# Kernel tuning notes

Hardware: AMD Instinct MI355X
Metric: run time of the kernel (lower is better)

Reference implementation:

```python
"""Hybrid streaming-encoder block: parallel differential-attention and mLSTM branches read the same
RMS-normalised input through one combined input projection. Each branch is projected to D_MODEL,
the two are merged by per-channel sigmoid gates computed from the input, and one output projection
follows. Then come a squared-ReLU MLP, a gated per-layer input embedding and a final RMSNorm.
All mixing is chunk-causal (CHUNK = 64 frames).

Inputs:  x (BATCH, SEQ, D_MODEL) float32, p (DEPTH, BATCH, SEQ, 256) float32, plus per-layer
         weights stacked on a leading DEPTH axis.
Output:  (BATCH, SEQ, D_MODEL).
"""
import math
import jax, jax.numpy as jnp
from jax import lax
import numpy as np

D_MODEL = 2048
BATCH = 8
SEQ = 2048
DEPTH = 1

CHUNK = 64
Q_BLOCK = 128
EPS = 1e-6
MIX_WIDTH = D_MODEL
DA_HEADS = 8
DA_V_DIM = (MIX_WIDTH // 2) // DA_HEADS
DA_QK_DIM = DA_V_DIM // 2
DA_WIDTH = DA_HEADS * DA_V_DIM
DA_QK_WIDTH = DA_HEADS * 2 * DA_QK_DIM
ML_HEADS = 4
ML_HEAD_DIM = (MIX_WIDTH // 2) // ML_HEADS
ML_WIDTH = ML_HEADS * ML_HEAD_DIM
CONV_K = 4
D_FF = 4 * D_MODEL
PLE_DIM = 256
SPLIT_SIZES = (DA_QK_WIDTH, DA_QK_WIDTH, DA_WIDTH,
               ML_WIDTH, ML_WIDTH, ML_WIDTH, ML_WIDTH, ML_HEADS, ML_HEADS,
               D_MODEL, D_MODEL)
IN_COLS = sum(SPLIT_SIZES)
NEG_INF = -1e30


def rmsnorm(x, g):
    xf = x.astype(jnp.float32)
    y = xf * lax.rsqrt(jnp.mean(xf * xf, axis=-1, keepdims=True) + EPS)
    return (y * g.astype(jnp.float32)).astype(x.dtype)


def diff_attention(q, k, v, lam_q1, lam_k1, lam_q2, lam_k2, sub_g, lambda_init):
    """Differential attention, NoPE, block-causal chunk mask, swept over 128-query blocks.
    q, k: (B, S, DA_QK_WIDTH); v: (B, S, DA_WIDTH) -> (B, S, DA_WIDTH)."""
    bsz, seq = q.shape[0], q.shape[1]
    qf = q.astype(jnp.float32).reshape(bsz, seq, DA_HEADS, 2, DA_QK_DIM) * (DA_QK_DIM ** -0.5)
    kf = k.astype(jnp.float32).reshape(bsz, seq, DA_HEADS, 2, DA_QK_DIM)
    vf = v.astype(jnp.float32).reshape(bsz, seq, DA_HEADS, DA_V_DIM)
    f32 = jnp.float32
    lam = (jnp.exp(jnp.sum(lam_q1.astype(f32) * lam_k1.astype(f32)))
           - jnp.exp(jnp.sum(lam_q2.astype(f32) * lam_k2.astype(f32))) + lambda_init)
    outs = []
    for blk in range(seq // Q_BLOCK):
        q0 = blk * Q_BLOCK
        k_end = q0 + Q_BLOCK
        s = jnp.einsum('bqhmd,bkhmd->bhmqk', qf[:, q0:k_end], kf[:, :k_end])
        mask = (np.arange(k_end)[None, :] // CHUNK) <= (np.arange(q0, k_end)[:, None] // CHUNK)
        a = jax.nn.softmax(jnp.where(mask, s, NEG_INF), axis=-1)
        w = a[:, :, 0] - lam * a[:, :, 1]
        outs.append(jnp.einsum('bhqk,bkhd->bqhd', w, vf[:, :k_end]))
    o = jnp.concatenate(outs, axis=1)
    o = rmsnorm(o, sub_g) * (1.0 - lambda_init)
    return o.reshape(bsz, seq, DA_WIDTH).astype(q.dtype)


def causal_conv_silu(x, w, b):
    """Depthwise causal (left-padded) conv over time, then SiLU. x (B,S,C), w (CONV_K,C), b (C,)."""
    seq = x.shape[1]
    xp = jnp.pad(x, ((0, 0), (CONV_K - 1, 0), (0, 0)))
    y = b + sum(xp[:, j:j + seq] * w[j] for j in range(CONV_K))
    return jax.nn.silu(y)


def _to_chunks(t):
    """(B, S, H, ...) -> (NC, B, H, CHUNK, ...)."""
    bsz, seq, h = t.shape[0], t.shape[1], t.shape[2]
    t = jnp.swapaxes(t, 1, 2).reshape(bsz, h, seq // CHUNK, CHUNK, *t.shape[3:])
    return jnp.moveaxis(t, 2, 0)


def mlstm_chunkwise(q, k, v, log_i, log_f):
    """Stabilised mLSTM in chunkwise-parallel form.
    q, k, v: (B,S,H,d) float32; log_i (exponential input gate, log space), log_f (log sigmoid forget): (B,S,H).
    Returns h: (B,S,H,d)."""
    bsz, seq, nh, d = q.shape
    qc = _to_chunks(q * (d ** -0.5))
    kc = _to_chunks(k)
    vc = _to_chunks(v)
    ic = _to_chunks(log_i)
    bc = jnp.cumsum(_to_chunks(log_f), axis=-1)
    causal = np.tril(np.ones((CHUNK, CHUNK), dtype=bool))

    def step(carry, xs):
        c_prev, n_prev, m_prev = carry
        q_c, k_c, v_c, i_c, b_c = xs
        dlog = b_c[..., :, None] - b_c[..., None, :] + i_c[..., None, :]
        dlog = jnp.where(causal, dlog, NEG_INF)
        inter_log = b_c + m_prev[..., None]
        m_t = jnp.maximum(inter_log, jnp.max(dlog, axis=-1))
        dmat = jnp.exp(dlog - m_t[..., None])
        inter_w = jnp.exp(inter_log - m_t)
        s = jnp.einsum('bhld,bhsd->bhls', q_c, k_c) * dmat
        num = (jnp.einsum('bhls,bhsd->bhld', s, v_c)
               + inter_w[..., None] * jnp.einsum('bhld,bhde->bhle', q_c, c_prev))
        den = jnp.sum(s, axis=-1) + inter_w * jnp.einsum('bhld,bhd->bhl', q_c, n_prev)
        h_out = num / jnp.maximum(jnp.abs(den), jnp.exp(-m_t))[..., None]
        b_last = b_c[..., -1]
        upd_log = b_last[..., None] - b_c + i_c
        m_new = jnp.maximum(b_last + m_prev, jnp.max(upd_log, axis=-1))
        w_s = jnp.exp(upd_log - m_new[..., None])
        decay = jnp.exp(b_last + m_prev - m_new)
        c_new = decay[..., None, None] * c_prev + jnp.einsum('bhs,bhsd,bhse->bhde', w_s, k_c, v_c)
        n_new = decay[..., None] * n_prev + jnp.einsum('bhs,bhsd->bhd', w_s, k_c)
        return (c_new, n_new, m_new), h_out

    init = (jnp.zeros((bsz, nh, d, d), jnp.float32),
            jnp.zeros((bsz, nh, d), jnp.float32),
            jnp.zeros((bsz, nh), jnp.float32))
    _, hs = lax.scan(step, init, (qc, kc, vc, ic, bc))
    return jnp.transpose(hs, (1, 0, 3, 2, 4)).reshape(bsz, seq, nh, d)


def setup_inputs(seed: int = 0) -> dict:
    key = jax.random.key(seed)
    ks = jax.random.split(key, 24)
    f32 = jnp.float32

    def nrm(k, shape, scale):
        return jax.random.normal(k, shape, f32) * scale

    def gain(k, shape):
        return 1.0 + 0.05 * jax.random.normal(k, shape, f32)

    return {
        'x': nrm(ks[0], (BATCH, SEQ, D_MODEL), 1.0),
        'p': nrm(ks[1], (DEPTH, BATCH, SEQ, PLE_DIM), 1.0),
        'g_mix': gain(ks[2], (DEPTH, D_MODEL)),
        'w_in': nrm(ks[3], (DEPTH, D_MODEL, IN_COLS), D_MODEL ** -0.5),
        'conv_w': nrm(ks[4], (DEPTH, CONV_K, 2 * ML_WIDTH), CONV_K ** -0.5),
        'conv_b': nrm(ks[5], (DEPTH, 2 * ML_WIDTH), 0.02),
        'b_i': nrm(ks[6], (DEPTH, ML_HEADS), 0.1) - 1.0,
        'b_f': nrm(ks[7], (DEPTH, ML_HEADS), 0.5) + 3.0,
        'lam_q1': nrm(ks[8], (DEPTH, DA_QK_DIM), 0.1),
        'lam_k1': nrm(ks[9], (DEPTH, DA_QK_DIM), 0.1),
        'lam_q2': nrm(ks[10], (DEPTH, DA_QK_DIM), 0.1),
        'lam_k2': nrm(ks[11], (DEPTH, DA_QK_DIM), 0.1),
        'da_sub_g': gain(ks[12], (DEPTH, DA_V_DIM)),
        'ml_norm_g': gain(ks[13], (DEPTH, ML_WIDTH)),
        'w_pa': nrm(ks[14], (DEPTH, DA_WIDTH, D_MODEL), DA_WIDTH ** -0.5),
        'w_pb': nrm(ks[15], (DEPTH, ML_WIDTH, D_MODEL), ML_WIDTH ** -0.5),
        'w_o': nrm(ks[16], (DEPTH, D_MODEL, D_MODEL), D_MODEL ** -0.5),
        'g_mlp': gain(ks[17], (DEPTH, D_MODEL)),
        'w_up': nrm(ks[18], (DEPTH, D_MODEL, D_FF), D_MODEL ** -0.5),
        'w_down': nrm(ks[19], (DEPTH, D_FF, D_MODEL), D_FF ** -0.5),
        'g_ple': gain(ks[20], (DEPTH, D_MODEL)),
        'w_ple_gate': nrm(ks[21], (DEPTH, D_MODEL, D_MODEL), D_MODEL ** -0.5),
        'w_ple_proj': nrm(ks[22], (DEPTH, PLE_DIM, D_MODEL), PLE_DIM ** -0.5),
        'g_final': gain(ks[23], (D_MODEL,)),
    }


def reference(x, p, g_mix, w_in, conv_w, conv_b, b_i, b_f, lam_q1, lam_k1, lam_q2, lam_k2,
              da_sub_g, ml_norm_g, w_pa, w_pb, w_o, g_mlp, w_up, w_down, g_ple, w_ple_gate,
              w_ple_proj, g_final):
    bsz, seq, _ = x.shape
    f32 = jnp.float32
    split_at = np.cumsum(SPLIT_SIZES)[:-1].tolist()
    ml_shape = (bsz, seq, ML_HEADS, ML_HEAD_DIM)
    for i in range(DEPTH):
        lambda_init = 0.8 - 0.6 * math.exp(-0.3 * i)
        h = rmsnorm(x, g_mix[i])
        (a_q, a_k, a_v, m_q, m_k, m_v, m_o, m_i, m_f, gate_a, gate_b) = jnp.split(
            h @ w_in[i], split_at, axis=-1)
        y_a = diff_attention(a_q, a_k, a_v, lam_q1[i], lam_k1[i], lam_q2[i], lam_k2[i],
                             da_sub_g[i], lambda_init)
        qk = causal_conv_silu(jnp.concatenate([m_q, m_k], axis=-1), conv_w[i], conv_b[i])
        m_q, m_k = jnp.split(qk, 2, axis=-1)
        log_i = (m_i + b_i[i]).astype(f32)
        log_f = jax.nn.log_sigmoid((m_f + b_f[i]).astype(f32))
        hm = mlstm_chunkwise(m_q.astype(f32).reshape(ml_shape), m_k.astype(f32).reshape(ml_shape),
                             m_v.astype(f32).reshape(ml_shape), log_i, log_f)
        hm = rmsnorm(hm, ml_norm_g[i].reshape(ML_HEADS, ML_HEAD_DIM)).reshape(bsz, seq, ML_WIDTH)
        y_b = (jax.nn.sigmoid(m_o.astype(f32)) * hm).astype(x.dtype)
        merged = (jax.nn.sigmoid(gate_a) * (y_a @ w_pa[i])
                  + jax.nn.sigmoid(gate_b) * (y_b @ w_pb[i]))
        x = x + merged @ w_o[i]
        u = rmsnorm(x, g_mlp[i]) @ w_up[i]
        x = x + jnp.square(jax.nn.relu(u)) @ w_down[i]
        ple_gate = jax.nn.sigmoid(rmsnorm(x, g_ple[i]) @ w_ple_gate[i])
        x = x + ple_gate * (p[i] @ w_ple_proj[i])
    return rmsnorm(x, g_final)
```

## Files before the change

### kernel.hip

```cpp
#include <hip/hip_runtime.h>
#include <hip/hip_cooperative_groups.h>
#include <cstdio>
#include <cstdint>
namespace cg = cooperative_groups;
namespace pg8 {
#define PG8_LAS __attribute__((address_space(3)))
typedef unsigned short bf16_t;
typedef short bf16x8 __attribute__((ext_vector_type(8)));
typedef float f32x4 __attribute__((ext_vector_type(4)));
typedef unsigned u32x4 __attribute__((ext_vector_type(4)));
constexpr int BM = 256, BK = 64, HALF = 128, HTB = HALF * BK * 2  , STAGE_BYTES = 8 * HTB, NXCD = 8, WGM = 8;

__host__ __device__ __forceinline__ int lds_byte(int r, int c) { const int st = (r >> 4) * 2 + (c >> 5), rr = r & 15, cc = c & 31, ob = rr * 64 + cc * 2; return st * 1024 + (ob ^ (((ob >> 9) & 1) << 5)); }
__host__ __device__ __forceinline__ void stage_rc(int b, int& R, int& C) { const int st = b / 1024, sb = b % 1024, swz = sb ^ (((sb >> 9) & 1) << 5); R = (st >> 1) * 16 + swz / 64; C = (st & 1) * 32 + (swz % 64) / 2; }
__host__ __device__ __forceinline__ int perm32(int rho) { const int n = rho >> 4, i = rho & 15; return 8 * (i >> 2) + 4 * n + (i & 3); }

struct Unit { int pm, pn; };
struct Gemm { const bf16_t* A; const bf16_t* Bt; int M, N, K; };

struct StaticOrder {
    int nM, nN, nwg, G, c;
    __host__ __device__ void init(int M, int N, int G_, int c_) { nM = M / BM; nN = N / BM; nwg = nM * nN; G = G_; c = c_; }
    __host__ __device__ bool next(int i, Unit& u) const {
        const long L = (long)i * G + c; if (L >= nwg) return false;
// ... 290 lines not shown
#undef PG8_SCHED
}
}

#ifndef PG8_SP2
#define PG8_SP2 true
#endif
#ifndef PG8_ALIGN
#define PG8_ALIGN true
#endif
#ifndef REPEAT_PHASE
#define REPEAT_PHASE -1
#endif
#define NREP(k) ((k) == REPEAT_PHASE ? 2 : 1)
#ifndef EXTRA_PHASE
#define EXTRA_PHASE -1
#endif
#ifndef PG8_ALIGN_HEAVY
#define PG8_ALIGN_HEAVY true
#endif
#ifndef MK_N_LAUNCHES
#define MK_N_LAUNCHES 1
#endif
#define LAS __attribute__((address_space(3)))
using pg8::bf16_t; using pg8::bf16x8; using pg8::f32x4; using pg8::u32x4; using pg8::u32x2; using pg8::pkbf; using pg8::bflo; using pg8::bfhi; using pg8::sigm; using pg8::RMS_EPS;
typedef float f32x16 __attribute__((ext_vector_type(16)));
#define MFMA32(a, b, c) __builtin_amdgcn_mfma_f32_32x32x16_bf16((a), (b), (c), 0, 0, 0)
#define MFMA16(a, b, c) __builtin_amdgcn_mfma_f32_16x16x32_bf16((a), (b), (c), 0, 0, 0)

constexpr int T = 16384, DM = 2048, DFF = 8192, INC = 11272, NPH = 11;
constexpr size_t MiB = (size_t)1 << 20;
constexpr size_t WS_MISC = 0, WS_QF = 224 * MiB, WS_KF = 256 * MiB, WS_VTF = 288 * MiB, WS_MVT = 320 * MiB, WS_MERGED = 352 * MiB;
constexpr size_t WS_WIN = 416 * MiB, WS_WVT = 452 * MiB, WS_WPA = 460 * MiB, WS_WPB = 464 * MiB, WS_WO = 468 * MiB, WS_WPG = 476 * MiB, WS_WPP = 484 * MiB, WS_PB = 485 * MiB;
constexpr size_t WS_GATES = 493 * MiB, WS_SS = 494 * MiB, WS_CTL = 496 * MiB, CTL_BYTES = 16384, WS_END = 497 * MiB;
constexpr int LDS_XB = 147392;
constexpr size_t WS_ACT = 0, WS_PP = 0, WS_XB = 256 * MiB, WS_WUP = 320 * MiB, WS_WDOWN = 416 * MiB;
constexpr size_t DO_H = 0, DO_YA = 0, DO_YB = 32 * MiB, DO_HRAW = 64 * MiB, DO_KCT = 96 * MiB;
constexpr size_t WS_QC = 352 * MiB, WS_KC = 384 * MiB;
constexpr int LDS_BYTES = 147456;

__device__ __forceinline__ float wave_sum(float v) {
#pragma unroll
    for (int o = 1; o < 64; o <<= 1) v += __shfl_xor(v, o);
    return v;
}
#define LDS_WAIT() asm volatile("s_waitcnt lgkmcnt(0)" ::: "memory")

__device__ __forceinline__ void transpose_item(const float* W, int ldw, int K, int srccol, const float* gain, bf16_t* WT, int n0, int k0, LAS float* scr, int lane) {
#pragma unroll 8
    for (int i = 0; i < 32; ++i) { const int kk = 2 * i + (lane >> 5); float v = W[(size_t)(k0 + kk) * ldw + srccol + (lane & 31)]; if (gain) v *= gain[k0 + kk]; scr[kk * 33 + (lane & 31)] = v; }
    LDS_WAIT();
    const int c = lane & 7;
#pragma unroll
    for (int j = 0; j < 4; ++j) { const int n = (lane >> 3) + 8 * j; const LAS float* s = scr + (8 * c) * 33 + n;
        u32x4 o; o.x = pkbf(s[0 * 33], s[1 * 33]); o.y = pkbf(s[2 * 33], s[3 * 33]); o.z = pkbf(s[4 * 33], s[5 * 33]); o.w = pkbf(s[6 * 33], s[7 * 33]);
        *(u32x4*)(WT + (size_t)(n0 + n) * K + k0 + 8 * c) = o; }
    LDS_WAIT();
}
__device__ __forceinline__ void transpose_job(const float* W, int ldw, int K, int N, const float* gain, bf16_t* WT, int mode, LAS float* scr, int gw, int NGW, int lane) {
    const int nblk = N / 32, items = (K / 64) * nblk;
    for (int it = gw; it < items; it += NGW) {
        const int kb = it / nblk, nb = it % nblk, n0 = 32 * nb;
        int src = n0;
        if (mode == 1) src = n0 < 2048 ? n0 : (n0 < 4096 ? n0 + 1024 : (n0 < 5120 ? n0 + 2048 : n0 + 2056));
        if (mode == 2) src = n0 < 1024 ? n0 + 2048 : n0 + 4096;
        transpose_item(W, ldw, K, src, gain, WT, n0, 64 * kb, scr, lane);
    }
}

__device__ __forceinline__ void attn_block_unit2(LAS unsigned char* lds, const bf16_t* __restrict__ Qf, const bf16_t* __restrict__ Kf, const bf16_t* __restrict__ VtF, bf16_t* __restrict__ ya, const float* __restrict__ subg, float lam,
                                                 int bh, int j, int tid, int wid, int lane) {
    const int r32 = lane & 31, hi = lane >> 5, qg = 8 * j + wid, nst = 4 * j + 4, myst = 4 * j + (wid >> 1) + 1;
    const int foff = hi * 512 + r32 * 16;
    LAS unsigned* park = (LAS unsigned*)(lds + 49152 + wid * 8192) + lane;
    const bf16_t* gv = VtF + (size_t)(bh * 64) * 4096 + tid * 8;
    f32x16 o[4];
#pragma unroll 1
    for (int mp = 0; mp < 2; ++mp) {
        bf16x8 q[4];
#pragma unroll
        for (int d0 = 0; d0 < 4; ++d0) q[d0] = *(const bf16x8*)(Qf + ((size_t)(((((bh * 2 + mp) * 64 + qg) * 4 + d0) * 2 + hi)) * 32 + r32) * 8);
        const bf16_t* gk = Kf + (size_t)((bh * 2 + mp) * 64) * 2048 + tid * 8;
        o[0] = f32x16{}; o[1] = f32x16{}; o[2] = f32x16{}; o[3] = f32x16{};
        float mrun = 0.f; bool first = true;
        f32x16 negm = {}, ol = {};
        const unsigned omsk = (r32 == 0) ? 0x3F803F80u : 0u; u32x4 ow4; ow4.x = omsk; ow4.y = omsk; ow4.z = omsk; ow4.w = omsk; const bf16x8 onesf = __builtin_bit_cast(bf16x8, ow4);
        u32x4 pk = *(const u32x4*)gk, pv0 = *(const u32x4*)gv, pv1 = *(const u32x4*)(gv + 4096);
        *(LAS u32x4*)(lds + tid * 16) = pk; *(LAS u32x4*)(lds + 8192 + tid * 16) = pv0; *(LAS u32x4*)(lds + 16384 + tid * 16) = pv1;
        __syncthreads();
        for (int st = 0; st < nst; ++st) {
            LAS unsigned char* buf = lds + (st & 1) * 24576; LAS unsigned char* nbuf = lds + ((st + 1) & 1) * 24576;
            if (st + 1 < nst) { pk = *(const u32x4*)(gk + (size_t)(st + 1) * 4096); pv0 = *(const u32x4*)(gv + (size_t)(st + 1) * 8192); pv1 = *(const u32x4*)(gv + (size_t)(st + 1) * 8192 + 4096); }
            if (st < myst) {
#pragma unroll
                for (int u = 0; u < 2; ++u) {
                    f32x16 sc = negm;
#pragma unroll
                    for (int d0 = 0; d0 < 4; ++d0) { const bf16x8 kf = *(const LAS bf16x8*)(buf + u * 4096 + d0 * 1024 + foff); sc = MFMA32(kf, q[d0], sc); }
                    float t = sc[0];
#pragma unroll
                    for (int r = 1; r < 16; ++r) t = fmaxf(t, sc[r]);
                    t = fmaxf(t, __shfl_xor(t, 32));
                    if (first || __any(t > 0.f)) {
                        const float n = first ? t : fmaxf(t, 0.f), al = first ? 0.f : __builtin_amdgcn_exp2f(-n);
                        ol[0] *= al;
#pragma unroll
                        for (int eb = 0; eb < 4; ++eb)
#pragma unroll
                            for (int r = 0; r < 16; ++r) o[eb][r] *= al;
                        mrun += n;
#pragma unroll
                        for (int r = 0; r < 16; ++r) { negm[r] = -mrun; sc[r] -= n; }
                        first = false;
                    }
                    float p[16];
#pragma unroll
                    for (int r = 0; r < 16; ++r) p[r] = __builtin_amdgcn_exp2f(sc[r]);
                    u32x4 w0, w1; w0.x = pkbf(p[0], p[1]); w0.y = pkbf(p[2], p[3]); w0.z = pkbf(p[4], p[5]); w0.w = pkbf(p[6], p[7]);
                    w1.x = pkbf(p[8], p[9]); w1.y = pkbf(p[10], p[11]); w1.z = pkbf(p[12], p[13]); w1.w = pkbf(p[14], p[15]);
                    const bf16x8 pf0 = __builtin_bit_cast(bf16x8, w0), pf1 = __builtin_bit_cast(bf16x8, w1);
                    ol = MFMA32(onesf, pf0, ol); ol = MFMA32(onesf, pf1, ol);
#pragma unroll
                    for (int eb = 0; eb < 4; ++eb) { const bf16x8 v0 = *(const LAS bf16x8*)(buf + 8192 + u * 8192 + (eb * 2 + 0) * 1024 + foff), v1 = *(const LAS bf16x8*)(buf + 8192 + u * 8192 + (eb * 2 + 1) * 1024 + foff);
                        o[eb] = MFMA32(v0, pf0, o[eb]); o[eb] = MFMA32(v1, pf1, o[eb]); }
                }
            }
            if (st + 1 < nst) { *(LAS u32x4*)(nbuf + tid * 16) = pk; *(LAS u32x4*)(nbuf + 8192 + tid * 16) = pv0; *(LAS u32x4*)(nbuf + 16384 + tid * 16) = pv1; }
            __syncthreads();
        }
        const float lrun = __shfl(ol[0], r32);
        if (mp == 0) { const float il = 1.f / lrun;
#pragma unroll
            for (int eb = 0; eb < 4; ++eb)
#pragma unroll
                for (int r = 0; r < 16; r += 2) park[(eb * 8 + (r >> 1)) * 64] = pkbf(o[eb][r] * il, o[eb][r + 1] * il);
        } else { const float c2 = -lam / lrun;
#pragma unroll
            for (int eb = 0; eb < 4; ++eb)
#pragma unroll
                for (int r = 0; r < 16; r += 2) { const unsigned w = park[(eb * 8 + (r >> 1)) * 64]; o[eb][r] = bflo(w) + c2 * o[eb][r]; o[eb][r + 1] = bfhi(w) + c2 * o[eb][r + 1]; }
        }
    }
    float ss = 0.f;
#pragma unroll
    for (int eb = 0; eb < 4; ++eb)
#pragma unroll
        for (int r = 0; r < 16; ++r) ss += o[eb][r] * o[eb][r];
    ss += __shfl_xor(ss, 32);
    const float rn = __builtin_amdgcn_rsqf(ss * (1.f / 128.f) + RMS_EPS) * 0.8f;
    const int b = bh >> 3, h = bh & 7;
    bf16_t* dst = ya + (size_t)(b * 2048 + qg * 32 + r32) * 1024 + h * 128;
#pragma unroll
    for (int eb = 0; eb < 4; ++eb)
#pragma unroll
        for (int g = 0; g < 4; ++g) { const int e0 = 32 * eb + 8 * g + 4 * hi; const f32x4 gg = *(const f32x4*)(subg + e0);
            u32x2 w; w.x = pkbf(o[eb][4 * g] * rn * gg[0], o[eb][4 * g + 1] * rn * gg[1]); w.y = pkbf(o[eb][4 * g + 2] * rn * gg[2], o[eb][4 * g + 3] * rn * gg[3]);
            *(u32x2*)(dst + e0) = w; }
}

__device__ __forceinline__ void conv_prepass2(LAS unsigned char* lds, const bf16_t* __restrict__ MISC_, const float* __restrict__ conv_w, const float* __restrict__ conv_b, bf16_t* __restrict__ QC_, bf16_t* __restrict__ KC_, bf16_t* __restrict__ KCT_,
                                              int blk, int nblk, int tid) {
    constexpr int TPK = 72;
    LAS bf16_t* tile = (LAS bf16_t*)lds;
    const int cpl = tid & 255, th = tid >> 8;
    for (int it = blk; it < 1024; it += nblk) {
        const int cg_ = it & 3, tb = it >> 2, ch = cg_ * 512 + 2 * cpl, trow0 = tb * 64 + th * 32; const bool isk = cg_ >= 2, seqstart = (trow0 & 2047) == 0;
        const bf16_t* src = MISC_ + (size_t)trow0 * 7168 + ch;
        float cw0[4], cw1[4];
#pragma unroll
        for (int j = 0; j < 4; ++j) { cw0[j] = conv_w[j * 2048 + ch]; cw1[j] = conv_w[j * 2048 + ch + 1]; }
        const float cb0 = conv_b[ch], cb1 = conv_b[ch + 1], osc = isk ? 1.f : 0.0625f;
        bf16_t* dst = (isk ? KC_ : QC_) + (size_t)trow0 * 1024 + (ch & 1023);
        float xa[3], xb[3];
#pragma unroll
        for (int j = 0; j < 3; ++j) { unsigned w = 0u; if (!seqstart) w = *(const unsigned*)(src - (size_t)(3 - j) * 7168); xa[j] = bflo(w); xb[j] = bfhi(w); }
#pragma unroll
        for (int g = 0; g < 4; ++g) {
            float ya_[8], yb_[8];
#pragma unroll
            for (int i = 0; i < 8; ++i) { const int tt = g * 8 + i;
                const unsigned w = *(const unsigned*)(src + (size_t)tt * 7168); const float x0 = bflo(w), x1 = bfhi(w);
                float y0 = cb0 + cw0[0] * xa[0] + cw0[1] * xa[1] + cw0[2] * xa[2] + cw0[3] * x0;
                float y1 = cb1 + cw1[0] * xb[0] + cw1[1] * xb[1] + cw1[2] * xb[2] + cw1[3] * x1;
                xa[0] = xa[1]; xa[1] = xa[2]; xa[2] = x0; xb[0] = xb[1]; xb[1] = xb[2]; xb[2] = x1;
                y0 = y0 * sigm(y0) * osc; y1 = y1 * sigm(y1) * osc; ya_[i] = y0; yb_[i] = y1;
                *(unsigned*)(dst + (size_t)tt * 1024) = pkbf(y0, y1); }
            if (isk) {
                u32x4 wa, wb; wa.x = pkbf(ya_[0], ya_[1]); wa.y = pkbf(ya_[2], ya_[3]); wa.z = pkbf(ya_[4], ya_[5]); wa.w = pkbf(ya_[6], ya_[7]);
                wb.x = pkbf(yb_[0], yb_[1]); wb.y = pkbf(yb_[2], yb_[3]); wb.z = pkbf(yb_[4], yb_[5]); wb.w = pkbf(yb_[6], yb_[7]);
                *(LAS u32x4*)(tile + (2 * cpl) * TPK + th * 32 + g * 8) = wa; *(LAS u32x4*)(tile + (2 * cpl + 1) * TPK + th * 32 + g * 8) = wb; }
        }
        if (isk) {
            __syncthreads();
#pragma unroll
            for (int i = 0; i < 8; ++i) { const int idx = tid + 512 * i, row = idx >> 3, seg = idx & 7;
                *(u32x4*)(KCT_ + (size_t)((cg_ - 2) * 512 + row) * 16384 + tb * 64 + 8 * seg) = *(const LAS u32x4*)(tile + row * TPK + 8 * seg); }
            __syncthreads();
        }
    }
}

__device__ __forceinline__ void mlstm_unit(LAS unsigned char* lds, const bf16_t* __restrict__ QC, const bf16_t* __restrict__ KC, const bf16_t* __restrict__ KCT, const bf16_t* __restrict__ MvT, const float* __restrict__ gates,
                                           bf16_t* __restrict__ hraw, int b, int hh, int es, int tid, int wid, int lane) {
    constexpr int QP = 264, TP = 72;
    LAS bf16_t* qs = (LAS bf16_t*)(lds);
    LAS bf16_t* ks = (LAS bf16_t*)(lds + 33792);
    LAS bf16_t* kT = (LAS bf16_t*)(lds + 67584);
    LAS bf16_t* Cb = (LAS bf16_t*)(lds + 104448);
    LAS bf16_t* Sb = (LAS bf16_t*)(lds + 121344);
    LAS float* nvec = (LAS float*)(lds + 130560);
    LAS float* aS = (LAS float*)(lds + 132608);
    LAS float* ML = aS + 64; LAS float* IW = aS + 128; LAS float* EM = aS + 192; LAS float* WS = aS + 256;
    LAS bf16_t* Vs = (LAS bf16_t*)(lds + 134144);
// ... 98 lines not shown
#define XB_XGEN(j)  (2304 + 64 * (j))
#define XB_TOP      3328
#define XB_TOPGEN   3392
#define XCD_BAR_WORDS 3456
#define XB_SPIN_CAP (1u << 18)

__device__ __forceinline__ unsigned xb_ld(unsigned* p)              { return __hip_atomic_load(p, __ATOMIC_RELAXED, __HIP_MEMORY_SCOPE_AGENT); }
__device__ __forceinline__ unsigned xb_add(unsigned* p, unsigned v) { return __hip_atomic_fetch_add(p, v, __ATOMIC_RELAXED, __HIP_MEMORY_SCOPE_AGENT); }
__device__ __forceinline__ unsigned xb_xcc_id() { return (unsigned)__builtin_amdgcn_s_getreg((3 << 11) | 20) & 0xFu; }
#define XB_SPIN(cond, bar) do { unsigned _sp = 0; while (cond) { __builtin_amdgcn_s_sleep(1); \
    if ((++_sp & 255u) == 0u) { if (xb_ld(&(bar)[XB_TMO])) break; if (_sp > XB_SPIN_CAP) { atomicAdd(&(bar)[XB_TMO], 1u); break; } } } } while (0)

struct XcdBarrier {
    unsigned* bar; unsigned x;
    volatile LAS unsigned* st;
};

__device__ __forceinline__ XcdBarrier xcd_barrier_post(unsigned* bar, volatile LAS unsigned* st) {
    XcdBarrier b; b.bar = bar; b.x = xb_xcc_id(); b.st = st;
    if (threadIdx.x == 0) (void)xb_add(&bar[XB_XCNT(b.x)], 1u);
    return b;
}
__device__ __forceinline__ void xcd_barrier_complete(unsigned* bar, unsigned x, unsigned& nloc, unsigned& nx) {
    const unsigned G = gridDim.x * gridDim.y * gridDim.z;
    unsigned sum, cnt, mine, sp = 0u;
    for (;;) {
        sum = 0u; cnt = 0u; mine = 0u;
#pragma unroll
        for (unsigned j = 0; j < 16; ++j) { const unsigned c = xb_ld(&bar[XB_XCNT(j)]); sum += c; cnt += (c > 0u) ? 1u : 0u; mine = (j == x) ? c : mine; }
        if (sum == G) break;
        __builtin_amdgcn_s_sleep(1);
        if ((++sp & 255u) == 0u) { if (xb_ld(&bar[XB_TMO])) break; if (sp > XB_SPIN_CAP) { atomicAdd(&bar[XB_TMO], 1u); break; } }
    }
    nloc = mine > 0u ? mine : 1u; nx = cnt > 0u ? cnt : 1u;
}

__device__ __forceinline__ void xcd_barrier(const XcdBarrier& b) {
    asm volatile("s_waitcnt vmcnt(0)" ::: "memory");
    __syncthreads();
    if (threadIdx.x == 0) {
        unsigned* bar = b.bar;
        __builtin_amdgcn_s_waitcnt(0);
        unsigned nloc = b.st[0], nx = b.st[1];
        if (nloc == 0u) { xcd_barrier_complete(bar, b.x, nloc, nx); b.st[0] = nloc; b.st[1] = nx; }
        const unsigned old = xb_add(&bar[XB_XSUB(b.x)], 1u);
        const unsigned gen = old / nloc;
        if (old + 1u == (gen + 1u) * nloc) {
            __builtin_amdgcn_fence(__ATOMIC_RELEASE, "agent");
            asm volatile("s_waitcnt vmcnt(0)" ::: "memory");
            const unsigned og = xb_add(&bar[XB_TOP], 1u);
            const unsigned tg = og / nx;
            if (og + 1u == (tg + 1u) * nx) xb_add(&bar[XB_TOPGEN], 1u);
            else XB_SPIN(xb_ld(&bar[XB_TOPGEN]) == tg, bar);
            __builtin_amdgcn_fence(__ATOMIC_ACQUIRE, "agent");
            xb_add(&bar[XB_XGEN(b.x)], 1u);
            asm volatile("s_waitcnt vmcnt(0)" ::: "memory");
        } else {
            XB_SPIN(xb_ld(&bar[XB_XGEN(b.x)]) == gen, bar);
            __builtin_amdgcn_fence(__ATOMIC_ACQUIRE, "agent");
            asm volatile("s_waitcnt vmcnt(0)" ::: "memory");
        }
    }
    __syncthreads();
}

struct Args { const float* in[24]; float* out; unsigned char* ws; int ph_lo, ph_hi; };
enum { I_X = 0, I_P, I_GMIX, I_WIN, I_CONVW, I_CONVB, I_BI, I_BF, I_LQ1, I_LK1, I_LQ2, I_LK2, I_SUBG, I_MLG, I_WPA, I_WPB, I_WO, I_GMLP, I_WUP, I_WDOWN, I_GPLE, I_WPG, I_WPP, I_GFIN };

__global__ void __launch_bounds__(512, 2) mega_fwd(Args args) {
    extern __shared__ __attribute__((aligned(16))) unsigned char lds_raw[];
    LAS unsigned char* lds = (LAS unsigned char*)lds_raw;
    cg::grid_group grid = cg::this_grid();
    const int tid = threadIdx.x, lane = tid & 63, wid = __builtin_amdgcn_readfirstlane(tid >> 6);
    const int G = gridDim.x, gw = blockIdx.x * 8 + wid, NGW = G * 8;
    const int vblk = (G % 8 == 0) ? (int)(blockIdx.x % 8) * (G / 8) + (int)(blockIdx.x / 8) : (int)blockIdx.x;
    unsigned char* ws = args.ws; unsigned char* dob = (unsigned char*)args.out;
    const int lo = args.ph_lo, hi_ph = args.ph_hi;
#ifndef ONLY_PHASE
#define PH_EN(k) true
#else
#define PH_EN(k) ((k) == ONLY_PHASE)
#endif
#define IN(k) (PH_EN(k) && lo <= (k) && (k) < hi_ph)
#define SEAM(k) do { if (IN(k) && IN((k) + 1)) { if ((k) == 0) grid.sync(); else xcd_barrier(xbar); } } while (0)
    volatile LAS unsigned* xst = (volatile LAS unsigned*)(lds + LDS_XB);
    if (tid == 0) { xst[0] = 0u; xst[1] = 0u; }
    __syncthreads();
    XcdBarrier xbar; xbar.bar = (unsigned*)(ws + WS_CTL); xbar.x = 0; xbar.st = xst;
    if (hi_ph - lo > 1) xbar = xcd_barrier_post((unsigned*)(ws + WS_CTL), xst);
#define MISC ((bf16_t*)(ws + WS_MISC))
#define Qf ((bf16_t*)(ws + WS_QF))
#define Kf ((bf16_t*)(ws + WS_KF))
#define VtF ((bf16_t*)(ws + WS_VTF))
#define MvT ((bf16_t*)(ws + WS_MVT))
#define MERGED ((bf16_t*)(ws + WS_MERGED))
#define WIN ((bf16_t*)(ws + WS_WIN))
#define WVT ((bf16_t*)(ws + WS_WVT))
#define WPA ((bf16_t*)(ws + WS_WPA))
#define WPB ((bf16_t*)(ws + WS_WPB))
#define WO ((bf16_t*)(ws + WS_WO))
#define WPG ((bf16_t*)(ws + WS_WPG))
#define WPP ((bf16_t*)(ws + WS_WPP))
#define PB ((bf16_t*)(ws + WS_PB))
#define GATES ((float*)(ws + WS_GATES))
#define SS ((float*)(ws + WS_SS))
#define ACT ((bf16_t*)(ws + WS_ACT))
#define PP ((float*)(ws + WS_PP))
#define XB ((bf16_t*)(ws + WS_XB))
#define WUP ((bf16_t*)(ws + WS_WUP))
#define WDOWN ((bf16_t*)(ws + WS_WDOWN))
#define HB ((bf16_t*)(dob + DO_H))
#define YA ((bf16_t*)(dob + DO_YA))
#define YB ((bf16_t*)(dob + DO_YB))
#define HRAW ((bf16_t*)(dob + DO_HRAW))
#define KCT ((bf16_t*)(dob + DO_KCT))
#define QC ((bf16_t*)(ws + WS_QC))
#define KC ((bf16_t*)(ws + WS_KC))
    LAS float* scr = (LAS float*)(lds + wid * 8448);

    if (IN(0)) for (int rep = 0; rep < NREP(0); ++rep) {
        const float* w_in = args.in[I_WIN];
        transpose_job(w_in, INC, DM, 9216, nullptr, WIN, 1, scr, gw, NGW, lane);
        transpose_job(w_in, INC, DM, 2048, nullptr, WVT, 2, scr, gw, NGW, lane);
        transpose_job(args.in[I_WPA], DM, 1024, DM, nullptr, WPA, 0, scr, gw, NGW, lane);
        transpose_job(args.in[I_WPB], DM, 1024, DM, nullptr, WPB, 0, scr, gw, NGW, lane);
        transpose_job(args.in[I_WO], DM, DM, DM, nullptr, WO, 0, scr, gw, NGW, lane);
        transpose_job(args.in[I_WPG], DM, DM, DM, args.in[I_GPLE], WPG, 0, scr, gw, NGW, lane);
        transpose_job(args.in[I_WPP], DM, 256, DM, nullptr, WPP, 0, scr, gw, NGW, lane);
        { const float* p = args.in[I_P];
            for (size_t i = ((size_t)blockIdx.x * 512 + tid) * 8; i < (size_t)T * 256; i += (size_t)G * 512 * 8) { const f32x4 a = *(const f32x4*)(p + i), b = *(const f32x4*)(p + i + 4);
                u32x4 w; w.x = pkbf(a[0], a[1]); w.y = pkbf(a[2], a[3]); w.z = pkbf(b[0], b[1]); w.w = pkbf(b[2], b[3]); *(u32x4*)(PB + i) = w; }
            for (int i = blockIdx.x * 512 + tid; i < 3 * T; i += G * 512) SS[i] = 0.f; }
        __syncthreads();
        LAS float* tab = (LAS float*)lds;
        for (int idx = tid; idx < 2 * DM; idx += 512) { const int k = idx >> 1, half = idx & 1; const f32x4 v = *(const f32x4*)(w_in + (size_t)k * INC + 7168 + 4 * half);
#pragma unroll
            for (int i = 0; i < 4; ++i) tab[(4 * half + i) * DM + k] = v[i]; }
        __syncthreads();
        const float* x = args.in[I_X]; const float* gmix = args.in[I_GMIX];
        for (int row = gw; row < T; row += NGW) {
            const f32x4* xr = (const f32x4*)(x + (size_t)row * DM) + lane; f32x4 v[8]; float s = 0.f;
#pragma unroll
            for (int j = 0; j < 8; ++j) { v[j] = xr[64 * j]; s += (v[j][0] * v[j][0] + v[j][1] * v[j][1]) + (v[j][2] * v[j][2] + v[j][3] * v[j][3]); }
            const float rs = 1.0f / sqrtf(wave_sum(s) * (1.f / DM) + RMS_EPS);
#pragma unroll
            for (int j = 0; j < 8; ++j) { const f32x4 g4 = *((const f32x4*)gmix + lane + 64 * j); v[j] = v[j] * rs * g4;
                u32x2 w; w.x = pkbf(v[j][0], v[j][1]); w.y = pkbf(v[j][2], v[j][3]); *((u32x2*)(HB + (size_t)row * DM) + lane + 64 * j) = w; }
            float myg = 0.f;
#pragma unroll 1
            for (int jj = 0; jj < 8; ++jj) { float acc = 0.f;
#pragma unroll
                for (int j = 0; j < 8; ++j) { const f32x4 t4 = *((const LAS f32x4*)(tab + jj * DM) + lane + 64 * j); acc += (v[j][0] * t4[0] + v[j][1] * t4[1]) + (v[j][2] * t4[2] + v[j][3] * t4[3]); }
                acc = wave_sum(acc); if (lane == jj) myg = acc; }
            if (lane < 8) { float r;
                if (lane < 4) r = myg + args.in[I_BI][lane];
                else { const float z = myg + args.in[I_BF][lane - 4]; r = fminf(z, 0.f) - log1pf(__expf(-fabsf(z))); }
                GATES[(size_t)row * 8 + lane] = r; }
        }
        __syncthreads();
    }
    SEAM(0);
    if (IN(1)) for (int rep = 0; rep < NREP(1); ++rep) {
        { pg8::Gemm g{HB, WIN, T, 9216, DM}; pg8::StaticOrder S; S.init(T, 9216, G, (int)blockIdx.x);
          pg8::EpiInProj E{Qf, Kf, MISC, 0.125f * 1.4426950408889634f};
          pg8::gemm_phase<pg8::EpiInProj, pg8::StaticOrder, PG8_ALIGN, PG8_SP2>(lds, g, S, E); }
        { pg8::Gemm g{WVT, HB, 2048, T, DM}; pg8::StaticOrder S; S.init(2048, T, G, (int)blockIdx.x);
          pg8::EpiVT E{VtF, MvT};
          pg8::gemm_phase<pg8::EpiVT, pg8::StaticOrder, PG8_ALIGN, PG8_SP2>(lds, g, S, E); }
    }
    SEAM(1);
    if (IN(2)) {
        for (int rep = 0; rep < NREP(12); ++rep) transpose_job(args.in[I_WDOWN], DM, DFF, DM, nullptr, WDOWN, 0, scr, gw, NGW, lane);
        __syncthreads();
        for (int rep = 0; rep < NREP(2); ++rep) conv_prepass2(lds, MISC, args.in[I_CONVW], args.in[I_CONVB], QC, KC, KCT, (int)blockIdx.x, G, tid);
        __syncthreads();
    }
    SEAM(2);
    if (IN(3)) {
        for (int rep = 0; rep < NREP(3); ++rep)
        for (int u = vblk; u < 256; u += G)
            mlstm_unit(lds, QC, KC, KCT, MvT, GATES, HRAW, u >> 5, (u >> 3) & 3, u & 7, tid, wid, lane);
    }
    SEAM(3);
    if (IN(4)) {
        { const float* __restrict__ mlg = args.in[I_MLG]; const bf16_t* __restrict__ hr = HRAW; const bf16_t* __restrict__ mo = MISC + 2048; bf16_t* __restrict__ yb = YB;
          f32x4 g4[4];
#pragma unroll
          for (int hh = 0; hh < 4; ++hh) g4[hh] = *(const f32x4*)(mlg + hh * 256 + 4 * lane);
          for (int rp = gw; rp < T / 2; rp += NGW) {
            u32x2 hw[2][4], ow[2][4]; const int row = 2 * rp, row1 = 2 * rp + 1, bb = row >> 11, sq = row & 2047;
#pragma unroll
            for (int hh = 0; hh < 4; ++hh) { const int c0 = hh * 256 + 4 * lane; const size_t ho = ((size_t)((bb * 4 + hh) * 8 + (lane >> 3)) * 2048 + sq) * 32 + 4 * (lane & 7);
                hw[0][hh] = *(const u32x2*)(hr + ho); ow[0][hh] = *(const u32x2*)(mo + (size_t)row * 7168 + c0);
                hw[1][hh] = *(const u32x2*)(hr + ho + 32); ow[1][hh] = *(const u32x2*)(mo + (size_t)row1 * 7168 + c0); }
#pragma unroll
            for (int r = 0; r < 2; ++r) { const int rw = r ? row1 : row;
#pragma unroll
                for (int hh = 0; hh < 4; ++hh) { const int c0 = hh * 256 + 4 * lane;
                    const float h0 = bflo(hw[r][hh].x), h1 = bfhi(hw[r][hh].x), h2 = bflo(hw[r][hh].y), h3 = bfhi(hw[r][hh].y);
                    const float rn = 1.0f / sqrtf(wave_sum((h0 * h0 + h1 * h1) + (h2 * h2 + h3 * h3)) * (1.f / 256.f) + RMS_EPS);
                    u32x2 w; w.x = pkbf(h0 * rn * g4[hh][0] * bflo(ow[r][hh].x), h1 * rn * g4[hh][1] * bfhi(ow[r][hh].x)); w.y = pkbf(h2 * rn * g4[hh][2] * bflo(ow[r][hh].y), h3 * rn * g4[hh][3] * bfhi(ow[r][hh].y));
                    *(u32x2*)(yb + (size_t)rw * 1024 + c0) = w; } }
          } }
// ... 19 lines not shown
    if (IN(6)) {
        transpose_job(args.in[I_WUP], DFF, DM, DFF, args.in[I_GMLP], WUP, 0, scr, gw, NGW, lane);
        __syncthreads();
        pg8::Gemm g{MERGED, WO, T, DM, DM}; pg8::StaticOrder S; S.init(T, DM, G, (int)blockIdx.x);
        pg8::EpiResB E{args.in[I_X], nullptr, XB, SS};
        pg8::gemm_phase<pg8::EpiResB, pg8::StaticOrder, PG8_ALIGN_HEAVY, PG8_SP2>(lds, g, S, E);
    }
    SEAM(6);
    if (IN(7)) for (int rep = 0; rep < NREP(7); ++rep) {
        pg8::Gemm g{XB, WUP, T, DFF, DM}; pg8::StaticOrder S; S.init(T, DFF, G, (int)blockIdx.x);
        pg8::EpiUp E{ACT, SS};
        pg8::gemm_phase<pg8::EpiUp, pg8::StaticOrder, PG8_ALIGN, PG8_SP2>(lds, g, S, E);
    }
    SEAM(7);
    if (IN(8)) {
        pg8::Gemm g{ACT, WDOWN, T, DM, DFF}; pg8::StaticOrder S; S.init(T, DM, G, (int)blockIdx.x);
        pg8::EpiResB E{nullptr, XB, XB, SS + T};
        pg8::gemm_phase<pg8::EpiResB, pg8::StaticOrder, PG8_ALIGN_HEAVY, PG8_SP2>(lds, g, S, E);
    }
    SEAM(8);
    if (IN(9)) {
        bf16_t* GB = (bf16_t*)(ws + WS_PP);
        { pg8::Gemm g{XB, WPG, T, DM, DM}; pg8::StaticOrder S; S.init(T, DM, G, (int)blockIdx.x);
          pg8::EpiGate E{GB, SS + T};
          pg8::gemm_phase<pg8::EpiGate, pg8::StaticOrder, PG8_ALIGN, PG8_SP2>(lds, g, S, E); }
        { int kpp = 256; asm volatile("" : "+s"(kpp)); pg8::Gemm g{PB, WPP, T, DM, kpp}; pg8::StaticOrder S; S.init(T, DM, G, (int)blockIdx.x);
          pg8::EpiPle3 E{XB, GB, SS + 2 * T};
          pg8::gemm_phase<pg8::EpiPle3, pg8::StaticOrder, PG8_ALIGN_HEAVY, PG8_SP2>(lds, g, S, E); }
    }
    SEAM(9);
    if (IN(10)) {
        const float* __restrict__ gfin = args.in[I_GFIN]; const bf16_t* __restrict__ xb = XB; float* __restrict__ outp = args.out;
        for (int row = gw; row < T; row += NGW) {
            const float rs = 1.0f / sqrtf(SS[2 * T + row] * (1.f / DM) + RMS_EPS);
            const u32x2* xr = (const u32x2*)(xb + (size_t)row * DM) + lane; f32x4* orow = (f32x4*)(outp + (size_t)row * DM) + lane;
#pragma unroll
            for (int j = 0; j < 8; ++j) { const u32x2 w = xr[64 * j]; const f32x4 g4 = *((const f32x4*)gfin + lane + 64 * j);
                f32x4 v; v[0] = bflo(w.x) * rs * g4[0]; v[1] = bfhi(w.x) * rs * g4[1]; v[2] = bflo(w.y) * rs * g4[2]; v[3] = bfhi(w.y) * rs * g4[3]; orow[64 * j] = v; }
        }
    }
#undef IN
#undef SEAM
#undef MISC
#undef Qf
#undef Kf
#undef VtF
#undef MvT
#undef MERGED
#undef WIN
#undef WVT
#undef WPA
#undef WPB
#undef WO
#undef WPG
#undef WPP
#undef PB
#undef GATES
#undef SS
#undef ACT
#undef PP
#undef XB
#undef WUP
#undef WDOWN
#undef HB
#undef YA
#undef YB
#undef HRAW
#undef KCT
#undef QC
#undef KC
}

extern "C" void kernel_launch(void* const* d_in, const int* in_sizes, int n_in, void* d_out, int out_size, void* d_ws, size_t ws_size, hipStream_t stream) {
    static int grid = 0;
    if (grid == 0) {
        if (n_in != 24 || out_size != T * DM || ws_size < WS_END) { fprintf(stderr, "kernel_launch: unexpected problem (n_in %d, out %d, ws %zu)\n", n_in, out_size, ws_size); grid = -1; return; }
        int dev = 0, cus = 0, per_cu = 0;
        if (hipGetDevice(&dev) != hipSuccess || hipDeviceGetAttribute(&cus, hipDeviceAttributeMultiprocessorCount, dev) != hipSuccess) { grid = -1; return; }
        if (hipFuncSetAttribute((const void*)mega_fwd, hipFuncAttributeMaxDynamicSharedMemorySize, LDS_BYTES) != hipSuccess) { fprintf(stderr, "kernel_launch: hipFuncSetAttribute failed\n"); grid = -1; return; }
        if (hipOccupancyMaxActiveBlocksPerMultiprocessor(&per_cu, (const void*)mega_fwd, 512, LDS_BYTES) != hipSuccess || per_cu < 1) { fprintf(stderr, "kernel_launch: occupancy query says %d\n", per_cu); (void)hipGetLastError(); grid = -1; return; }
        grid = cus;
    }
    if (grid < 0) return;
    if (hipMemsetAsync((char*)d_ws + WS_CTL, 0, CTL_BYTES, stream) != hipSuccess) { fprintf(stderr, "kernel_launch: hipMemsetAsync failed\n"); return; }
    Args a{};
    for (int i = 0; i < 24; ++i) a.in[i] = (const float*)d_in[i];
    a.out = (float*)d_out; a.ws = (unsigned char*)d_ws;
#if MK_N_LAUNCHES == 1
    a.ph_lo = 0; a.ph_hi = NPH;
    void* kargs[] = {&a};
    hipError_t e = hipLaunchCooperativeKernel((const void*)mega_fwd, dim3(grid), dim3(512), kargs, LDS_BYTES, stream);
    if (e != hipSuccess) fprintf(stderr, "kernel_launch: cooperative launch failed: %s (grid %d)\n", hipGetErrorString(e), grid);
#else
    for (int ph = 0; ph < NPH; ++ph) for (int rep = 0; rep < (ph == EXTRA_PHASE ? 2 : 1); ++rep) { a.ph_lo = ph; a.ph_hi = ph + 1; hipLaunchKernelGGL(mega_fwd, dim3(grid), dim3(512), LDS_BYTES, stream, a); }
#endif
}
```

Baseline: 2.654 ms.

## Track softmax row sum in registers and zero barrier state inside the kernel

The attention inner loop switches from an MFMA-with-ones trick plus a shifted negative-max accumulator to a standard online softmax: a running max, a running sum kept in registers, and exp2 of the score minus the max. This drops two MFMAs per tile and the per-row negm subtraction vector, at the cost of adding exp sums in scalar code. Separately, the host-side hipMemsetAsync of the barrier control words is removed. Block 0 now clears them in phase 0, and the XCD barrier post moves to after the first grid.sync so it only starts once the clear is visible. This saves a launch, but the reset now depends on phase 0 running in every launch configuration.

```diff
diff --git a/kernel.hip b/kernel.hip
--- a/kernel.hip
+++ b/kernel.hip
@@ -396,9 +396,7 @@
         for (int d0 = 0; d0 < 4; ++d0) q[d0] = *(const bf16x8*)(Qf + ((size_t)(((((bh * 2 + mp) * 64 + qg) * 4 + d0) * 2 + hi)) * 32 + r32) * 8);
         const bf16_t* gk = Kf + (size_t)((bh * 2 + mp) * 64) * 2048 + tid * 8;
         o[0] = f32x16{}; o[1] = f32x16{}; o[2] = f32x16{}; o[3] = f32x16{};
-        float mrun = 0.f; bool first = true;
-        f32x16 negm = {}, ol = {};
-        const unsigned omsk = (r32 == 0) ? 0x3F803F80u : 0u; u32x4 ow4; ow4.x = omsk; ow4.y = omsk; ow4.z = omsk; ow4.w = omsk; const bf16x8 onesf = __builtin_bit_cast(bf16x8, ow4);
+        float mrun = -INFINITY, lrun = 0.f;
         u32x4 pk = *(const u32x4*)gk, pv0 = *(const u32x4*)gv, pv1 = *(const u32x4*)(gv + 4096);
         *(LAS u32x4*)(lds + tid * 16) = pk; *(LAS u32x4*)(lds + 8192 + tid * 16) = pv0; *(LAS u32x4*)(lds + 16384 + tid * 16) = pv1;
         __syncthreads();
@@ -408,32 +406,27 @@
             if (st < myst) {
 #pragma unroll
                 for (int u = 0; u < 2; ++u) {
-                    f32x16 sc = negm;
+                    f32x16 sc = {};
 #pragma unroll
                     for (int d0 = 0; d0 < 4; ++d0) { const bf16x8 kf = *(const LAS bf16x8*)(buf + u * 4096 + d0 * 1024 + foff); sc = MFMA32(kf, q[d0], sc); }
                     float t = sc[0];
 #pragma unroll
                     for (int r = 1; r < 16; ++r) t = fmaxf(t, sc[r]);
                     t = fmaxf(t, __shfl_xor(t, 32));
-                    if (first || __any(t > 0.f)) {
-                        const float n = first ? t : fmaxf(t, 0.f), al = first ? 0.f : __builtin_amdgcn_exp2f(-n);
-                        ol[0] *= al;
+                    const float n = fmaxf(mrun, t);
+                    if (__any(n > mrun)) { const float al = __builtin_amdgcn_exp2f(mrun - n); lrun *= al;
 #pragma unroll
                         for (int eb = 0; eb < 4; ++eb)
 #pragma unroll
                             for (int r = 0; r < 16; ++r) o[eb][r] *= al;
-                        mrun += n;
-#pragma unroll
-                        for (int r = 0; r < 16; ++r) { negm[r] = -mrun; sc[r] -= n; }
-                        first = false;
-                    }
-                    float p[16];
-#pragma unroll
-                    for (int r = 0; r < 16; ++r) p[r] = __builtin_amdgcn_exp2f(sc[r]);
+                        mrun = n; }
+                    float p[16], e = 0.f;
+#pragma unroll
+                    for (int r = 0; r < 16; ++r) { p[r] = __builtin_amdgcn_exp2f(sc[r] - mrun); e += p[r]; }
+                    lrun += e;
                     u32x4 w0, w1; w0.x = pkbf(p[0], p[1]); w0.y = pkbf(p[2], p[3]); w0.z = pkbf(p[4], p[5]); w0.w = pkbf(p[6], p[7]);
                     w1.x = pkbf(p[8], p[9]); w1.y = pkbf(p[10], p[11]); w1.z = pkbf(p[12], p[13]); w1.w = pkbf(p[14], p[15]);
                     const bf16x8 pf0 = __builtin_bit_cast(bf16x8, w0), pf1 = __builtin_bit_cast(bf16x8, w1);
-                    ol = MFMA32(onesf, pf0, ol); ol = MFMA32(onesf, pf1, ol);
 #pragma unroll
                     for (int eb = 0; eb < 4; ++eb) { const bf16x8 v0 = *(const LAS bf16x8*)(buf + 8192 + u * 8192 + (eb * 2 + 0) * 1024 + foff), v1 = *(const LAS bf16x8*)(buf + 8192 + u * 8192 + (eb * 2 + 1) * 1024 + foff);
                         o[eb] = MFMA32(v0, pf0, o[eb]); o[eb] = MFMA32(v1, pf1, o[eb]); }
@@ -442,7 +435,7 @@
             if (st + 1 < nst) { *(LAS u32x4*)(nbuf + tid * 16) = pk; *(LAS u32x4*)(nbuf + 8192 + tid * 16) = pv0; *(LAS u32x4*)(nbuf + 16384 + tid * 16) = pv1; }
             __syncthreads();
         }
-        const float lrun = __shfl(ol[0], r32);
+        lrun += __shfl_xor(lrun, 32);
         if (mp == 0) { const float il = 1.f / lrun;
 #pragma unroll
             for (int eb = 0; eb < 4; ++eb)
@@ -707,12 +700,11 @@
 #define PH_EN(k) ((k) == ONLY_PHASE)
 #endif
 #define IN(k) (PH_EN(k) && lo <= (k) && (k) < hi_ph)
-#define SEAM(k) do { if (IN(k) && IN((k) + 1)) { if ((k) == 0) grid.sync(); else xcd_barrier(xbar); } } while (0)
+#define SEAM(k) do { if (IN(k) && IN((k) + 1)) { if ((k) == 0) { grid.sync(); xbar = xcd_barrier_post((unsigned*)(ws + WS_CTL), xst); } else xcd_barrier(xbar); } } while (0)
     volatile LAS unsigned* xst = (volatile LAS unsigned*)(lds + LDS_XB);
     if (tid == 0) { xst[0] = 0u; xst[1] = 0u; }
     __syncthreads();
     XcdBarrier xbar; xbar.bar = (unsigned*)(ws + WS_CTL); xbar.x = 0; xbar.st = xst;
-    if (hi_ph - lo > 1) xbar = xcd_barrier_post((unsigned*)(ws + WS_CTL), xst);
 #define MISC ((bf16_t*)(ws + WS_MISC))
 #define Qf ((bf16_t*)(ws + WS_QF))
 #define Kf ((bf16_t*)(ws + WS_KF))
@@ -744,6 +736,7 @@
     LAS float* scr = (LAS float*)(lds + wid * 8448);
 
     if (IN(0)) for (int rep = 0; rep < NREP(0); ++rep) {
+        if (blockIdx.x == 0) for (int i = tid; i < XCD_BAR_WORDS; i += 512) ((unsigned*)(ws + WS_CTL))[i] = 0u;
         const float* w_in = args.in[I_WIN];
         transpose_job(w_in, INC, DM, 9216, nullptr, WIN, 1, scr, gw, NGW, lane);
         transpose_job(w_in, INC, DM, 2048, nullptr, WVT, 2, scr, gw, NGW, lane);
@@ -929,7 +922,6 @@
         grid = cus;
     }
     if (grid < 0) return;
-    if (hipMemsetAsync((char*)d_ws + WS_CTL, 0, CTL_BYTES, stream) != hipSuccess) { fprintf(stderr, "kernel_launch: hipMemsetAsync failed\n"); return; }
     Args a{};
     for (int i = 0; i < 24; ++i) a.in[i] = (const float*)d_in[i];
     a.out = (float*)d_out; a.ws = (unsigned char*)d_ws;
```

After: 2.633 ms. About the same (-0.8%).
